# Performance work log

Measured on AMD Instinct MI355X. Metric: run time of the kernel, lower is better.

## Reference

```python
"""Hybrid post-norm (DeepNorm) diffusion backbone over a flattened latent grid with a context prefix.

Layers alternate token mixers (layer i uses mixer i mod 2), each followed by a SwiGLU FFN:
  mixer 0: 2-D neighbourhood attention (min(8,ROWS) x 16 clamped window, learned per-head 2-D
           relative-position bias) where latent queries also see all context keys in the same softmax;
  mixer 1: multi-scale centred mean pooling (windows 2/4/8/16 on four channel groups, minus the
           token), per-group linear map and per-channel scale; context pooled as its own sequence.
Every sub-layer: x <- LayerNorm(alpha * x + gate * f(x * (1 + scale) + shift)), with (shift, scale, gate)
from SiLU(c) (latent) or SiLU(c_ctx) (context) through the layer's adaLN linear map.

Inputs:  x (BATCH, SEQ, D_MODEL), c (BATCH, D_MODEL), ctx (BATCH, CTX_LEN, D_MODEL), c_ctx (D_MODEL,)
         plus per-layer parameters (see setup_inputs).
Output:  latent stream (BATCH, SEQ, D_MODEL).
"""
import jax, jax.numpy as jnp
from jax import lax
import numpy as np

D_MODEL = 2048
BATCH = 4
SEQ = 4096
DEPTH = 4

CTX_LEN = 256
GRID_W = 64
N_MIXERS = 2
N_HEADS = 16
HEAD_DIM = D_MODEL // N_HEADS
WIN_ROWS = 8
WIN_COLS = 16
Q_COLS = 16
K_COLS = Q_COLS + WIN_COLS
POOL_WINDOWS = (2, 4, 8, 16)
N_POOL_GROUPS = len(POOL_WINDOWS)
POOL_GROUP = D_MODEL // N_POOL_GROUPS
D_FF = -(-8 * D_MODEL // (3 * 256)) * 256
N_ADA = 6
LN_EPS = 1e-5
DN_ALPHA = (2 * DEPTH) ** 0.25
DN_BETA = (8 * DEPTH) ** -0.25
N_NA_LAYERS = len([i for i in range(DEPTH) if i % N_MIXERS == 0])
N_POOL_LAYERS = DEPTH - N_NA_LAYERS


def layer_norm(x, g, b):
    xf = x.astype(jnp.float32)
    mu = xf.mean(-1, keepdims=True)
    var = jnp.square(xf - mu).mean(-1, keepdims=True)
    y = (xf - mu) * lax.rsqrt(var + LN_EPS) * g.astype(jnp.float32) + b.astype(jnp.float32)
    return y.astype(x.dtype)


def ada_params(cond, w, b):
    return jnp.split(jax.nn.silu(cond) @ w + b, N_ADA, axis=-1)


def modulate(x, shift, scale):
    return x * (1 + scale) + shift


def split_heads(t):
    return t.reshape(*t.shape[:-1], N_HEADS, HEAD_DIM)


def neighbourhood_attention(q, k, v, k_ctx, v_ctx, rpb):
    B, L = q.shape[0], q.shape[1]
    rows = L // GRID_W
    kr = min(WIN_ROWS, rows)
    n_cb = GRID_W // Q_COLS
    scale = HEAD_DIM ** -0.5
    q_col = np.arange(GRID_W).reshape(n_cb, Q_COLS)
    win_start = np.clip(q_col - WIN_COLS // 2, 0, GRID_W - WIN_COLS)
    band_start = np.clip(np.arange(n_cb) * Q_COLS - WIN_COLS // 2, 0, GRID_W - K_COLS)
    key_col_np = band_start[:, None] + np.arange(K_COLS)
    kc = key_col_np[:, None, :]
    col_ok = (kc >= win_start[:, :, None]) & (kc < win_start[:, :, None] + WIN_COLS)
    col_ok = jnp.asarray(col_ok)[:, :, None, :]
    dc_idx = jnp.asarray(np.clip(kc - q_col[:, :, None] + WIN_COLS - 1, 0, 2 * WIN_COLS - 2))[:, :, None, :]
    key_col = jnp.asarray(key_col_np)
    qg = q.reshape(B, rows, GRID_W, N_HEADS, HEAD_DIM)
    kg = k.reshape(B, rows, GRID_W, N_HEADS, HEAD_DIM)
    vg = v.reshape(B, rows, GRID_W, N_HEADS, HEAD_DIM)
    n_win = kr * K_COLS

    def row_block(r):
        r0 = jnp.clip(r - kr // 2, 0, rows - kr)
        q_blk = lax.dynamic_index_in_dim(qg, r, axis=1, keepdims=False).reshape(B, n_cb, Q_COLS, N_HEADS, HEAD_DIM)
        k_blk = lax.dynamic_slice_in_dim(kg, r0, kr, axis=1)[:, :, key_col]
        v_blk = lax.dynamic_slice_in_dim(vg, r0, kr, axis=1)[:, :, key_col]
        dr_idx = (r0 + jnp.arange(kr) - r + WIN_ROWS - 1)[None, None, :, None]
        bias = rpb[:, dr_idx, dc_idx]
        s_win = jnp.einsum('bjqhd,brjkhd->bhjqrk', q_blk, k_blk).astype(jnp.float32) * scale
        s_win = jnp.where(col_ok, s_win + bias.astype(jnp.float32), -jnp.inf)
        s_win = s_win.reshape(B, N_HEADS, n_cb, Q_COLS, n_win)
        s_ctx = jnp.einsum('bjqhd,bchd->bhjqc', q_blk, k_ctx).astype(jnp.float32) * scale
        p = jax.nn.softmax(jnp.concatenate([s_win, s_ctx], axis=-1), axis=-1).astype(v.dtype)
        p_win = p[..., :n_win].reshape(B, N_HEADS, n_cb, Q_COLS, kr, K_COLS)
        p_ctx = p[..., n_win:]
        o = (jnp.einsum('bhjqrk,brjkhd->bjqhd', p_win, v_blk)
             + jnp.einsum('bhjqc,bchd->bjqhd', p_ctx, v_ctx))
        return o.reshape(B, GRID_W, D_MODEL)

    o = lax.map(row_block, jnp.arange(rows))
    return jnp.moveaxis(o, 0, 1).reshape(B, L, D_MODEL)


def context_attention(q_ctx, k_ctx, v_ctx):
    B, C = q_ctx.shape[0], q_ctx.shape[1]
    s = jnp.einsum('bqhd,bkhd->bhqk', q_ctx, k_ctx).astype(jnp.float32) * HEAD_DIM ** -0.5
    p = jax.nn.softmax(s, axis=-1).astype(v_ctx.dtype)
    return jnp.einsum('bhqk,bkhd->bqhd', p, v_ctx).reshape(B, C, D_MODEL)


def multiscale_pool(h, w_pool, scale):
    B, L, _ = h.shape
    hf = h.astype(jnp.float32)
    csum = jnp.concatenate([jnp.zeros_like(hf[:, :1]), lax.cumsum(hf, axis=1)], axis=1)
    t = np.arange(L)
    groups = []
    for g, w in enumerate(POOL_WINDOWS):
        lo = np.clip(t - w // 2, 0, L)
        hi = np.clip(t - w // 2 + w, 0, L)
        sl = slice(g * POOL_GROUP, (g + 1) * POOL_GROUP)
        cg = csum[..., sl]
        mean = (cg[:, hi] - cg[:, lo]) / jnp.asarray(hi - lo, dtype=jnp.float32)[:, None]
        groups.append(mean - hf[..., sl])
    pooled = jnp.stack(groups, axis=2).astype(h.dtype)
    y = jnp.einsum('blgc,gcd->blgd', pooled, w_pool).reshape(B, L, D_MODEL)
    return y * scale


def swiglu(h, w_in, w_out):
    gate, up = jnp.split(h @ w_in, 2, axis=-1)
    return (jax.nn.silu(gate) * up) @ w_out


def setup_inputs(seed: int = 0) -> dict:
    key = jax.random.key(seed)
    ks = jax.random.split(key, 20)
    f32 = jnp.float32

    def nrm(k, shape, s):
        return jax.random.normal(k, shape, f32) * s

    v_scale = jnp.concatenate([jnp.ones((2 * D_MODEL,), f32), jnp.full((D_MODEL,), DN_BETA, f32)])
    return {
        "x": nrm(ks[0], (BATCH, SEQ, D_MODEL), 1.0),
        "c": nrm(ks[1], (BATCH, D_MODEL), 1.0),
        "ctx": nrm(ks[2], (BATCH, CTX_LEN, D_MODEL), 1.0),
        "c_ctx": nrm(ks[3], (D_MODEL,), 1.0),
        "ada_w": nrm(ks[4], (DEPTH, D_MODEL, N_ADA * D_MODEL), 0.5 * D_MODEL ** -0.5),
        "ada_b": nrm(ks[5], (DEPTH, N_ADA * D_MODEL), 0.02),
        "ln_mix_g": 1.0 + nrm(ks[6], (DEPTH, D_MODEL), 0.02),
        "ln_mix_b": nrm(ks[7], (DEPTH, D_MODEL), 0.02),
        "ln_ffn_g": 1.0 + nrm(ks[8], (DEPTH, D_MODEL), 0.02),
        "ln_ffn_b": nrm(ks[9], (DEPTH, D_MODEL), 0.02),
        "na_w_qkv": nrm(ks[10], (N_NA_LAYERS, D_MODEL, 3 * D_MODEL), D_MODEL ** -0.5) * v_scale,
        "na_w_o": nrm(ks[11], (N_NA_LAYERS, D_MODEL, D_MODEL), DN_BETA * D_MODEL ** -0.5),
        "na_rpb": nrm(ks[12], (N_NA_LAYERS, N_HEADS, 2 * WIN_ROWS - 1, 2 * WIN_COLS - 1), 0.1),
        "pool_w": nrm(ks[13], (N_POOL_LAYERS, N_POOL_GROUPS, POOL_GROUP, POOL_GROUP), DN_BETA * POOL_GROUP ** -0.5),
        "pool_scale": 1.0 + nrm(ks[14], (N_POOL_LAYERS, D_MODEL), 0.05),
        "ffn_w_in": nrm(ks[15], (DEPTH, D_MODEL, 2 * D_FF), D_MODEL ** -0.5),
        "ffn_w_out": nrm(ks[16], (DEPTH, D_FF, D_MODEL), DN_BETA * D_FF ** -0.5),
    }


def reference(x, c, ctx, c_ctx, ada_w, ada_b, ln_mix_g, ln_mix_b, ln_ffn_g, ln_ffn_b,
              na_w_qkv, na_w_o, na_rpb, pool_w, pool_scale, ffn_w_in, ffn_w_out):
    last_na = max(i for i in range(DEPTH) if i % N_MIXERS == 0)
    xc = ctx
    for i in range(DEPTH):
        use_na = i % N_MIXERS == 0
        j = i // N_MIXERS
        update_ctx = i < last_na
        sh1, sc1, g1, sh2, sc2, g2 = [m[:, None, :] for m in ada_params(c, ada_w[i], ada_b[i])]
        h = modulate(x, sh1, sc1)
        if update_ctx or use_na:
            csh1, csc1, cg1, csh2, csc2, cg2 = ada_params(c_ctx, ada_w[i], ada_b[i])
            hc = modulate(xc, csh1, csc1)
        if use_na:
            w_qkv = na_w_qkv[j]
            q, k, v = [split_heads(t) for t in jnp.split(h @ w_qkv, 3, axis=-1)]
            k_c, v_c = [split_heads(t) for t in jnp.split(hc @ w_qkv[:, D_MODEL:], 2, axis=-1)]
            y = neighbourhood_attention(q, k, v, k_c, v_c, na_rpb[j]) @ na_w_o[j]
            if update_ctx:
                q_c = split_heads(hc @ w_qkv[:, :D_MODEL])
                yc = context_attention(q_c, k_c, v_c) @ na_w_o[j]
        else:
            y = multiscale_pool(h, pool_w[j], pool_scale[j])
            if update_ctx:
                yc = multiscale_pool(hc, pool_w[j], pool_scale[j])
        x = layer_norm(DN_ALPHA * x + g1 * y, ln_mix_g[i], ln_mix_b[i])
        x = layer_norm(DN_ALPHA * x + g2 * swiglu(modulate(x, sh2, sc2), ffn_w_in[i], ffn_w_out[i]),
                       ln_ffn_g[i], ln_ffn_b[i])
        if update_ctx:
            xc = layer_norm(DN_ALPHA * xc + cg1 * yc, ln_mix_g[i], ln_mix_b[i])
            xc = layer_norm(DN_ALPHA * xc + cg2 * swiglu(modulate(xc, csh2, csc2), ffn_w_in[i], ffn_w_out[i]),
                            ln_ffn_g[i], ln_ffn_b[i])
    return x
```

## Files before the change

### kernel.hip

```cpp
#include <hip/hip_runtime.h>
#include <cstdio>
#include <cstdint>

#ifndef MK_ONE_LAUNCH
#define MK_ONE_LAUNCH 1
#endif

namespace pg8 {
#define PG8_LAS __attribute__((address_space(3)))
typedef unsigned short bf16_t;
typedef short bf16x8 __attribute__((ext_vector_type(8)));
typedef float f32x4 __attribute__((ext_vector_type(4)));
typedef unsigned u32x4 __attribute__((ext_vector_type(4)));
constexpr int BM = 256, BK = 64, HALF = 128, HTB = HALF * BK * 2  , STAGE_BYTES = 8 * HTB, NXCD = 8, WGM = 8;

__host__ __device__ __forceinline__ int lds_byte(int r, int c) { const int st = (r >> 4) * 2 + (c >> 5), rr = r & 15, cc = c & 31, ob = rr * 64 + cc * 2; return st * 1024 + (ob ^ (((ob >> 9) & 1) << 5)); }
__host__ __device__ __forceinline__ void stage_rc(int b, int& R, int& C) { const int st = b / 1024, sb = b % 1024, swz = sb ^ (((sb >> 9) & 1) << 5); R = (st >> 1) * 16 + swz / 64; C = (st & 1) * 32 + (swz % 64) / 2; }
__host__ __device__ __forceinline__ int perm32(int rho) { const int n = rho >> 4, i = rho & 15; return 8 * (i >> 2) + 4 * n + (i & 3); }

__device__ __forceinline__ int opaque_v(int v) { asm volatile("" : "+v"(v)); return v; }
struct Unit { int pm, pn; };
struct Gemm { const bf16_t* A; const bf16_t* Bt; int M, N, K, lda, ldb, grp_pn, grp_k; };

struct StaticOrder {
    int nM, nN, nwg, G, c;
    __host__ __device__ void init(int M, int N, int G_, int c_) { nM = M / BM; nN = N / BM; nwg = nM * nN; G = G_; c = c_; }
    __host__ __device__ bool next(int i, Unit& u) const {
        const long L = (long)i * G + c; if (L >= nwg) return false;
        int wgid = (int)L; { const int q = nwg / NXCD, r = nwg % NXCD, xcd = wgid % NXCD, off = wgid / NXCD; wgid = (xcd < r ? xcd * (q + 1) : r * (q + 1) + (xcd - r) * q) + off; }
        const int nig = WGM * nN, gid = wgid / nig, fm = gid * WGM, gsz = (nM - fm) < WGM ? (nM - fm) : WGM;
        u.pm = fm + ((wgid % nig) % gsz); u.pn = (wgid % nig) / gsz; return true;
    }
    __device__ __forceinline__ void a_ready(const Unit&) const {}
    __device__ __forceinline__ void done(const Unit&) const {}
};

__device__ __forceinline__ unsigned cvt_pk_bf16(float lo, float hi) { unsigned r; asm volatile("v_cvt_pk_bf16_f32 %0, %1, %2" : "=v"(r) : "v"(lo), "v"(hi)); return r; }

struct EpiBf16 {
    static constexpr bool PERM = true, AFTER_DRAIN = false;
    bf16_t* O; int ldc;
    __device__ __forceinline__ void operator()(const f32x4 (&acc)[2][2][4][2], const Unit& u, int wr, int wc, int fr, int fq) const {
        const int row0 = u.pm * BM + wr * 64 + fr; const int col0 = u.pn * BM + wc * 32 + 8 * fq;
#pragma unroll
        for (int ai = 0; ai < 2; ++ai)
#pragma unroll
            for (int m = 0; m < 4; ++m) { bf16_t* rowp = O + (size_t)(row0 + ai * HALF + m * 16) * ldc + col0;
#pragma unroll
                for (int bj = 0; bj < 2; ++bj) { const f32x4 v0 = acc[ai][bj][m][0], v1 = acc[ai][bj][m][1];
                    u32x4 w; w.x = cvt_pk_bf16(v0[0], v0[1]); w.y = cvt_pk_bf16(v0[2], v0[3]); w.z = cvt_pk_bf16(v1[0], v1[1]); w.w = cvt_pk_bf16(v1[2], v1[3]);
                    *(u32x4*)(rowp + bj * HALF) = w; } }
    }
};
struct EpiSwiGLU {
    static constexpr bool PERM = true, AFTER_DRAIN = false;
    bf16_t* O; int ldc;
    __device__ __forceinline__ float act(float g, float u) const { return g * u * __builtin_amdgcn_rcpf(1.0f + __builtin_amdgcn_exp2f(g * -1.44269504089f)); }
    __device__ __forceinline__ void operator()(const f32x4 (&acc)[2][2][4][2], const Unit& u, int wr, int wc, int fr, int fq) const {
        const int row0 = u.pm * BM + wr * 64 + fr; const int col0 = u.pn * HALF + wc * 32 + 8 * fq;
#pragma unroll
        for (int ai = 0; ai < 2; ++ai)
#pragma unroll
            for (int m = 0; m < 4; ++m) { bf16_t* rowp = O + (size_t)(row0 + ai * HALF + m * 16) * ldc + col0;
                const f32x4 g0 = acc[ai][0][m][0], g1 = acc[ai][0][m][1], u0 = acc[ai][1][m][0], u1 = acc[ai][1][m][1];
                u32x4 w; w.x = cvt_pk_bf16(act(g0[0], u0[0]), act(g0[1], u0[1])); w.y = cvt_pk_bf16(act(g0[2], u0[2]), act(g0[3], u0[3]));
                w.z = cvt_pk_bf16(act(g1[0], u1[0]), act(g1[1], u1[1])); w.w = cvt_pk_bf16(act(g1[2], u1[2]), act(g1[3], u1[3]));
                *(u32x4*)rowp = w; }
    }
};
struct EpiRes {
    static constexpr bool PERM = false, AFTER_DRAIN = false;
    float* X; float* Xo; int ldx; const float* gate; int gate_stride; const float* colscale; float alpha;
    __device__ __forceinline__ void operator()(const f32x4 (&acc)[2][2][4][2], const Unit& u, int wr, int wc, int fr, int fq) const {
        const int row0 = u.pm * BM + wr * 64 + fr, col0 = u.pn * BM + wc * 32 + 4 * fq;
        const int cond = u.pm < 64 ? (u.pm >> 4) : 4;
        const float* gp = gate + (size_t)cond * gate_stride + col0;
        f32x4 gv[2][2];
#pragma unroll
        for (int bj = 0; bj < 2; ++bj)
#pragma unroll
            for (int n = 0; n < 2; ++n) { gv[bj][n] = *(const f32x4*)(gp + bj * HALF + n * 16); if (colscale) gv[bj][n] = gv[bj][n] * *(const f32x4*)(colscale + col0 + bj * HALF + n * 16); }
#pragma unroll
        for (int ai = 0; ai < 2; ++ai)
#pragma unroll
            for (int m = 0; m < 4; ++m) { const size_t ro = (size_t)(row0 + ai * HALF + m * 16) * ldx + col0; const float* rowp = X + ro; float* rowo = Xo + ro;
#pragma unroll
                for (int bj = 0; bj < 2; ++bj)
#pragma unroll
                    for (int n = 0; n < 2; ++n) { const f32x4 xv = *(const f32x4*)(rowp + bj * HALF + n * 16); *(f32x4*)(rowo + bj * HALF + n * 16) = xv * alpha + gv[bj][n] * acc[ai][bj][m][n]; }
                asm volatile("" ::: "memory"); }
    }
};

template <class Epi, class Sched, bool ALIGN_EPI = false, bool SP2 = false>
__device__ __forceinline__ void gemm_phase(PG8_LAS unsigned char* lds, const Gemm g, const Sched& S, const Epi& E) {
    const int tid = opaque_v(threadIdx.x), wid = __builtin_amdgcn_readfirstlane(tid >> 6), lane = tid & 63, wr = wid >> 2, wc = wid & 3, fr = lane & 15, fq = lane >> 4;
    const int K = g.K, nt = K / BK;
    unsigned voffA[2], voffB[2];
#pragma unroll
    for (int i = 0; i < 2; ++i) { int R, C; stage_rc(tid * 16 + i * 8192, R, C); const int Rb = Epi::PERM ? ((R & ~31) + perm32(R & 31)) : R;
        voffA[i] = (unsigned)(R * g.lda + C) * 2u; voffB[i] = (unsigned)(Rb * g.ldb + C) * 2u; }
    const size_t kstep = (size_t)(BK * 2);
    const size_t hstepA = (size_t)HALF * g.lda * 2, hstepB = (size_t)HALF * g.ldb * 2;
    const size_t tstepA = 2 * hstepA, tstepB = 2 * hstepB;
    const unsigned ldsw = (unsigned)wid * 1024u;
    const int aoff = lds_byte(wr * 64 + fr, fq * 8), boff = lds_byte(wc * 32 + fr, fq * 8);
#define PG8_SA(b, h) (((b) * 2 + (h)) * HTB)
#define PG8_SB(b, h) ((4 + (b) * 2 + (h)) * HTB)
#define PG8_STAGE(bufoff, gbase, voff) do { _Pragma("unroll") for (int _i = 0; _i < 2; ++_i) \
        __builtin_amdgcn_global_load_lds((const unsigned*)((const char*)(gbase) + (voff)[_i]), (PG8_LAS unsigned*)(lds + (bufoff) + ldsw + _i * 8192), 16, 0, 0); } while (0)
#define PG8_LDA(dst, b, h) do { _Pragma("unroll") for (int m = 0; m < 4; ++m) _Pragma("unroll") for (int k = 0; k < 2; ++k) dst[m][k] = *(const PG8_LAS bf16x8*)(lds + PG8_SA(b, h) + aoff + m * 2048 + k * 1024); } while (0)
#define PG8_LDB(dst, b, h) do { _Pragma("unroll") for (int n = 0; n < 2; ++n) _Pragma("unroll") for (int k = 0; k < 2; ++k) dst[n][k] = *(const PG8_LAS bf16x8*)(lds + PG8_SB(b, h) + boff + n * 2048 + k * 1024); } while (0)
#define PG8_MMA(ai, bj, At, Bt) do { __builtin_amdgcn_s_setprio(1); _Pragma("unroll") for (int m = 0; m < 4; ++m) _Pragma("unroll") for (int n = 0; n < 2; ++n) _Pragma("unroll") for (int k = 0; k < 2; ++k) \
        acc[ai][bj][m][n] = __builtin_amdgcn_mfma_f32_16x16x32_bf16(Bt[n][k], At[m][k], acc[ai][bj][m][n], 0, 0, 0); __builtin_amdgcn_s_setprio(0); } while (0)
#define PG8_WAIT_V(n) asm volatile("s_waitcnt vmcnt(" #n ")" ::: "memory")
#define PG8_WAIT_L(n) asm volatile("s_waitcnt lgkmcnt(" #n ")" ::: "memory")
#define PG8_BAR __builtin_amdgcn_s_barrier()
#define PG8_SCHED __builtin_amdgcn_sched_barrier(0)
#define PG8_AOF(u) ((size_t)(u).pm * tstepA + (g.grp_pn ? (size_t)((u).pn / g.grp_pn) * (size_t)g.grp_k * 2 : (size_t)0))
    Unit cur, nxt; int ui = 0;
    if (!S.next(0, cur)) return;
    f32x4 acc[2][2][4][2];
#pragma unroll
    for (int a = 0; a < 2; ++a)
#pragma unroll
        for (int b = 0; b < 2; ++b)
#pragma unroll
            for (int m = 0; m < 4; ++m)
#pragma unroll
                for (int n = 0; n < 2; ++n) acc[a][b][m][n] = (f32x4){0.f, 0.f, 0.f, 0.f};
    bf16x8 At[4][2], B0[2][2], B1[2][2];
    const char* cA = (const char*)g.A + PG8_AOF(cur); const char* cB = (const char*)g.Bt + (size_t)cur.pn * tstepB;
    S.a_ready(cur);
    if constexpr (SP2) {
        PG8_STAGE(PG8_SB(0, 0), cB, voffB); PG8_STAGE(PG8_SB(0, 1), cB + hstepB, voffB); PG8_STAGE(PG8_SA(0, 0), cA, voffA); PG8_STAGE(PG8_SA(0, 1), cA + hstepA, voffA);
        if (wr == 1) PG8_BAR;
        PG8_WAIT_V(2); PG8_BAR;
        PG8_STAGE(PG8_SB(1, 0), cB + kstep, voffB); PG8_STAGE(PG8_SA(1, 0), cA + kstep, voffA); PG8_STAGE(PG8_SB(1, 1), cB + hstepB + kstep, voffB);
        PG8_WAIT_V(6); PG8_BAR;
    } else {
        PG8_STAGE(PG8_SB(0, 0), cB, voffB); PG8_STAGE(PG8_SA(0, 0), cA, voffA); PG8_STAGE(PG8_SB(0, 1), cB + hstepB, voffB); PG8_STAGE(PG8_SA(0, 1), cA + hstepA, voffA);
        if (wr == 1) PG8_BAR;
        PG8_WAIT_V(4); PG8_BAR;
        PG8_STAGE(PG8_SB(1, 0), cB + kstep, voffB); PG8_STAGE(PG8_SA(1, 0), cA + kstep, voffA); PG8_STAGE(PG8_SB(1, 1), cB + hstepB + kstep, voffB);
        PG8_WAIT_V(6); PG8_BAR;
    }
    for (;;) {
        const bool has_next = S.next(ui + 1, nxt);
        const char* nA = has_next ? (const char*)g.A + PG8_AOF(nxt) : cA; const char* nB = has_next ? (const char*)g.Bt + (size_t)nxt.pn * tstepB : cB;
        for (int t = 0; t < nt; t += 2) {
            const bool last = (t == nt - 2);
            const char* a1 = cA + (size_t)(t + 1) * kstep;
            const char* a2 = last ? nA : cA + (size_t)(t + 2) * kstep; const char* b2 = last ? nB : cB + (size_t)(t + 2) * kstep;
            const char* a3 = a2 + kstep; const char* b3 = b2 + kstep;
            if (last && has_next) S.a_ready(nxt);
            if constexpr (SP2) {
            PG8_LDB(B0, 0, 0); PG8_LDB(B1, 0, 1); PG8_SCHED; PG8_LDA(At, 0, 0); PG8_STAGE(PG8_SA(1, 1), a1 + hstepA, voffA);
            PG8_WAIT_V(8); PG8_WAIT_L(0); PG8_BAR; PG8_MMA(0, 0, At, B0); PG8_MMA(0, 1, At, B1); PG8_BAR; PG8_SCHED;
            PG8_LDA(At, 0, 1); PG8_STAGE(PG8_SB(0, 0), b2, voffB); PG8_STAGE(PG8_SB(0, 1), b2 + hstepB, voffB); PG8_STAGE(PG8_SA(0, 0), a2, voffA);
            PG8_WAIT_V(8); PG8_WAIT_L(0); PG8_BAR; PG8_MMA(1, 0, At, B0); PG8_MMA(1, 1, At, B1); PG8_BAR; PG8_SCHED;
            PG8_LDB(B0, 1, 0); PG8_LDB(B1, 1, 1); PG8_SCHED; PG8_LDA(At, 1, 0); PG8_STAGE(PG8_SA(0, 1), a2 + hstepA, voffA);
            PG8_WAIT_V(8); PG8_WAIT_L(0); PG8_BAR; PG8_MMA(0, 0, At, B0); PG8_MMA(0, 1, At, B1); PG8_BAR; PG8_SCHED;
            PG8_LDA(At, 1, 1); PG8_STAGE(PG8_SB(1, 0), b3, voffB); PG8_STAGE(PG8_SB(1, 1), b3 + hstepB, voffB); PG8_STAGE(PG8_SA(1, 0), a3, voffA);
            PG8_WAIT_V(8); PG8_WAIT_L(0); PG8_BAR; PG8_MMA(1, 0, At, B0); PG8_MMA(1, 1, At, B1); PG8_BAR; PG8_SCHED;
            } else {
            PG8_LDB(B0, 0, 0); PG8_SCHED; PG8_LDA(At, 0, 0); PG8_STAGE(PG8_SA(1, 1), a1 + hstepA, voffA);
            PG8_WAIT_L(8); PG8_BAR; PG8_WAIT_L(0); PG8_MMA(0, 0, At, B0); PG8_BAR; PG8_SCHED;
            PG8_LDB(B1, 0, 1); PG8_STAGE(PG8_SB(0, 0), b2, voffB);
            PG8_BAR; PG8_WAIT_L(0); PG8_MMA(0, 1, At, B1); PG8_BAR;
            PG8_LDA(At, 0, 1); PG8_STAGE(PG8_SA(0, 0), a2, voffA);
            PG8_BAR; PG8_WAIT_L(0); PG8_MMA(1, 0, At, B0); PG8_BAR; PG8_SCHED;
            PG8_STAGE(PG8_SB(0, 1), b2 + hstepB, voffB);
            PG8_WAIT_V(6); PG8_BAR; PG8_MMA(1, 1, At, B1); PG8_BAR;
            PG8_LDB(B0, 1, 0); PG8_SCHED; PG8_LDA(At, 1, 0); PG8_STAGE(PG8_SA(0, 1), a2 + hstepA, voffA);
            PG8_WAIT_L(8); PG8_BAR; PG8_WAIT_L(0); PG8_MMA(0, 0, At, B0); PG8_BAR; PG8_SCHED;
            PG8_LDB(B1, 1, 1); PG8_STAGE(PG8_SB(1, 0), b3, voffB);
            PG8_BAR; PG8_WAIT_L(0); PG8_MMA(0, 1, At, B1); PG8_BAR;
            PG8_LDA(At, 1, 1); PG8_STAGE(PG8_SA(1, 0), a3, voffA);
            PG8_BAR; PG8_WAIT_L(0); PG8_MMA(1, 0, At, B0); PG8_BAR; PG8_SCHED;
            PG8_STAGE(PG8_SB(1, 1), b3 + hstepB, voffB);
            PG8_WAIT_V(6); PG8_BAR; PG8_MMA(1, 1, At, B1); PG8_BAR;
            }
        }
        if constexpr (ALIGN_EPI) { if (wr == 0) PG8_BAR; }
        if constexpr (!Epi::AFTER_DRAIN) { E(acc, cur, wr, wc, fr, fq); S.done(cur); }
        if (!has_next) break;
#pragma unroll
        for (int a = 0; a < 2; ++a)
#pragma unroll
            for (int b = 0; b < 2; ++b)
#pragma unroll
                for (int m = 0; m < 4; ++m)
#pragma unroll
                    for (int n = 0; n < 2; ++n) acc[a][b][m][n] = (f32x4){0.f, 0.f, 0.f, 0.f};
        cur = nxt; cA = nA; cB = nB; ++ui;
        if constexpr (ALIGN_EPI) { if (wr == 1) PG8_BAR; }
    }
    PG8_WAIT_V(0);
    if constexpr (!ALIGN_EPI) { if (wr == 0) PG8_BAR; }
    PG8_BAR;
#undef PG8_AOF
#undef PG8_SA
#undef PG8_SB
#undef PG8_STAGE
#undef PG8_LDA
#undef PG8_LDB
#undef PG8_MMA
#undef PG8_WAIT_V
#undef PG8_WAIT_L
#undef PG8_BAR
#undef PG8_SCHED
}
}

constexpr int NWAVES = 8;
constexpr int D = 2048, BATCH = 4, SEQ = 4096, DEPTH = 4, CTXL = 256, GRIDW = 64, NH = 16, HD = 128;
constexpr int DFF = 5632, NADA = 6;
constexpr int ML = BATCH * SEQ;
constexpr int MC = BATCH * CTXL;
constexpr int MR = ML + MC;
constexpr int NCOND = BATCH + 1;
constexpr int ADAW = NADA * D;
constexpr float LN_EPS = 1e-5f;
constexpr float DN_ALPHA = 1.6817928305074290f;
constexpr float ATT_SCALE = 0.08838834764831845f;
constexpr int KSPLIT = 32;

constexpr size_t MiB = 1u << 20;
constexpr size_t WS_CTL = 0, CTL_ZERO_BYTES = 1 * MiB;
constexpr size_t WS_ADA = 1 * MiB;
constexpr size_t WS_PART = 2 * MiB;
constexpr size_t WS_WQKV = 34 * MiB;
constexpr size_t WS_WO = 82 * MiB;
constexpr size_t WS_WPOOL = 98 * MiB;
constexpr size_t WS_WIN = 102 * MiB;
constexpr size_t WS_WOUT = 278 * MiB;
constexpr size_t WS_X = 366 * MiB;
constexpr size_t WS_H = 502 * MiB;
constexpr size_t WS_QKV = 570 * MiB;
constexpr size_t WS_O = 774 * MiB;
constexpr size_t WS_ACT = 842 * MiB;
constexpr size_t WS_DUMX = 1030 * MiB;
constexpr size_t WS_DUMH = 1166 * MiB;
// ... 40 lines not shown
__device__ __forceinline__ XcdBarrier xcd_barrier_post(unsigned* bar, volatile LAS unsigned* st) {
    XcdBarrier b; b.bar = bar; b.x = xb_xcc_id(); b.st = st;
    if (threadIdx.x == 0) (void)xb_add(&bar[XB_XCNT(b.x)], 1u);
    return b;
}
__device__ __forceinline__ void xcd_barrier_complete(unsigned* bar, unsigned x, unsigned& nloc, unsigned& nx) {
    const unsigned G = gridDim.x * gridDim.y * gridDim.z;
    unsigned sum, cnt, mine, sp = 0u;
    for (;;) {
        sum = 0u; cnt = 0u; mine = 0u;
#pragma unroll
        for (unsigned j = 0; j < 16; ++j) { const unsigned c = xb_ld(&bar[XB_XCNT(j)]); sum += c; cnt += (c > 0u) ? 1u : 0u; mine = (j == x) ? c : mine; }
        if (sum == G) break;
        __builtin_amdgcn_s_sleep(1);
        if ((++sp & 255u) == 0u) { if (xb_ld(&bar[XB_TMO])) break; if (sp > XB_SPIN_CAP) { atomicAdd(&bar[XB_TMO], 1u); break; } }
    }
    nloc = mine > 0u ? mine : 1u; nx = cnt > 0u ? cnt : 1u;
}
__device__ __forceinline__ void xcd_barrier(const XcdBarrier& b) {
    asm volatile("s_waitcnt vmcnt(0)" ::: "memory");
    __syncthreads();
    if (threadIdx.x == 0) {
        unsigned* bar = b.bar;
        __builtin_amdgcn_s_waitcnt(0);
        unsigned nloc = b.st[0], nx = b.st[1];
        if (nloc == 0u) { xcd_barrier_complete(bar, b.x, nloc, nx); b.st[0] = nloc; b.st[1] = nx; }
        const unsigned old = xb_add(&bar[XB_XSUB(b.x)], 1u);
        const unsigned gen = old / nloc;
        if (old + 1u == (gen + 1u) * nloc) {
            __builtin_amdgcn_fence(__ATOMIC_RELEASE, "agent");
            asm volatile("s_waitcnt vmcnt(0)" ::: "memory");
            const unsigned og = xb_add(&bar[XB_TOP], 1u);
            const unsigned tg = og / nx;
            if (og + 1u == (tg + 1u) * nx) xb_add(&bar[XB_TOPGEN], 1u);
            else XB_SPIN(xb_ld(&bar[XB_TOPGEN]) == tg, bar);
            __builtin_amdgcn_fence(__ATOMIC_ACQUIRE, "agent");
            xb_add(&bar[XB_XGEN(b.x)], 1u);
            asm volatile("s_waitcnt vmcnt(0)" ::: "memory");
        } else {
            XB_SPIN(xb_ld(&bar[XB_XGEN(b.x)]) == gen, bar);
            __builtin_amdgcn_fence(__ATOMIC_ACQUIRE, "agent");
            asm volatile("s_waitcnt vmcnt(0)" ::: "memory");
        }
    }
    __syncthreads();
}

struct Args {
    const float *x, *c, *ctx, *c_ctx, *ada_w, *ada_b, *ln_mix_g, *ln_mix_b, *ln_ffn_g, *ln_ffn_b, *na_w_qkv, *na_w_o, *na_rpb, *pool_w, *pool_scale, *ffn_w_in, *ffn_w_out;
    float* out; unsigned char* ws; int ph_lo, ph_hi;
};
struct Frame {
    LAS unsigned char* lds;
    volatile LAS unsigned* MISC;
    gu32* ctl;
    int tid, lane, wave;
    int vcu, G;
};

__device__ __forceinline__ float wave_sum(float v) {
#pragma unroll
    for (int o = 1; o < 64; o <<= 1) v += __shfl_xor(v, o);
    return v;
}
__device__ __forceinline__ float silu_f(float v) { return v / (1.0f + __expf(-v)); }

__device__ __forceinline__ void transpose_item(const float* W, int N, bf16* WT, int ldt, int drow0, LAS float* scr, int k0, int n0, int lane) {
#pragma unroll 8
    for (int i = 0; i < 32; ++i) { const int kk = 2 * i + (lane >> 5); scr[kk * 33 + (lane & 31)] = W[(size_t)(k0 + kk) * N + n0 + (lane & 31)]; }
    LDS_WAIT(); asm volatile("" ::: "memory");
    const int c = lane & 7;
#pragma unroll
    for (int j = 0; j < 4; ++j) { const int n = (lane >> 3) + 8 * j; const LAS float* s = scr + (8 * c) * 33 + n;
        v4u o; o.x = pk2(s[0 * 33], s[1 * 33]); o.y = pk2(s[2 * 33], s[3 * 33]); o.z = pk2(s[4 * 33], s[5 * 33]); o.w = pk2(s[6 * 33], s[7 * 33]);
        *(GAS v4u*)(WT + (size_t)(drow0 + n) * ldt + k0 + 8 * c) = o; }
    LDS_WAIT(); asm volatile("" ::: "memory");
}

__device__ __forceinline__ void p_convert_weights(Frame F, const Args& a) {
    F.tid = pg8::opaque_v(F.tid); F.lane = F.tid & 63;
    LAS float* scr = (LAS float*)(F.lds + RING_OFF + F.wave * 16384);
    const int gw = F.vcu * NWAVES + F.wave, NGW = F.G * NWAVES;
    unsigned char* ws = a.ws;
    constexpr int I_QKV = (D / 64) * (3 * D / 32), I_O = (D / 64) * (D / 32), I_POOL = (512 / 64) * (512 / 32), I_IN = (D / 64) * (2 * DFF / 32), I_OUT = (DFF / 64) * (D / 32);
    constexpr int T_QKV = 2 * I_QKV, T_O = 2 * I_O, T_POOL = 8 * I_POOL, T_IN = 4 * I_IN, T_OUT = 4 * I_OUT;
    constexpr int NITEMS = T_QKV + T_O + T_POOL + T_IN + T_OUT;
    for (int it = gw; it < NITEMS; it += NGW) {
        int r = it;
        if (r < T_QKV) { const int j = r / I_QKV, q = r % I_QKV, nblk = 3 * D / 32, kb = q / nblk, nb = q % nblk;
            transpose_item(a.na_w_qkv + (size_t)j * D * 3 * D, 3 * D, (bf16*)(ws + WS_WQKV) + (size_t)j * 3 * D * D, D, 32 * nb, scr, 64 * kb, 32 * nb, F.lane); continue; } r -= T_QKV;
        if (r < T_O) { const int j = r / I_O, q = r % I_O, nblk = D / 32, kb = q / nblk, nb = q % nblk;
            transpose_item(a.na_w_o + (size_t)j * D * D, D, (bf16*)(ws + WS_WO) + (size_t)j * D * D, D, 32 * nb, scr, 64 * kb, 32 * nb, F.lane); continue; } r -= T_O;
        if (r < T_POOL) { const int jg = r / I_POOL, q = r % I_POOL, nblk = 512 / 32, kb = q / nblk, nb = q % nblk;
            transpose_item(a.pool_w + (size_t)jg * 512 * 512, 512, (bf16*)(ws + WS_WPOOL) + (size_t)(jg >> 2) * D * 512, 512, (jg & 3) * 512 + 32 * nb, scr, 64 * kb, 32 * nb, F.lane); continue; } r -= T_POOL;
        if (r < T_IN) { const int l = r / I_IN, q = r % I_IN, nblk = 2 * DFF / 32, kb = q / nblk, nb = q % nblk; const int n0 = 32 * nb, bj = n0 / DFF, jj = n0 % DFF;
            transpose_item(a.ffn_w_in + (size_t)l * D * 2 * DFF, 2 * DFF, (bf16*)(ws + WS_WIN) + (size_t)l * 2 * DFF * D, D, 256 * (jj / 128) + 128 * bj + (jj % 128), scr, 64 * kb, n0, F.lane); continue; } r -= T_IN;
        { const int l = r / I_OUT, q = r % I_OUT, nblk = D / 32, kb = q / nblk, nb = q % nblk;
            transpose_item(a.ffn_w_out + (size_t)l * DFF * D, D, (bf16*)(ws + WS_WOUT) + (size_t)l * D * DFF, DFF, 32 * nb, scr, 64 * kb, 32 * nb, F.lane); }
    }
}
__device__ __forceinline__ void p_copy_x(Frame F, const Args& a) {
    F.tid = pg8::opaque_v(F.tid); F.lane = F.tid & 63;
    float* X = (float*)(a.ws + WS_X);
    const size_t n4l = (size_t)ML * D / 4, n4c = (size_t)MC * D / 4, stride = (size_t)F.G * 512;
    const f32x4* s0 = (const f32x4*)a.x; const f32x4* s1 = (const f32x4*)a.ctx; f32x4* d = (f32x4*)X;
    for (size_t i = (size_t)F.vcu * 512 + F.tid; i < n4l + n4c; i += stride) d[i] = i < n4l ? s0[i] : s1[i - n4l];
}
__device__ __forceinline__ void p_ada_partial(Frame F, const Args& a) {
    F.tid = pg8::opaque_v(F.tid); F.lane = F.tid & 63;
    LAS float* sc = (LAS float*)(F.lds + RING_OFF);
    float* PART = (float*)(a.ws + WS_PART);
    constexpr int NCC = ADAW / 2048, NITEMS = DEPTH * NCC * KSPLIT;
    for (int it = F.vcu; it < NITEMS; it += F.G) {
        const int kc = it % KSPLIT, cc = (it / KSPLIT) % NCC, l = it / (KSPLIT * NCC);
        __syncthreads();
        if (F.tid < NCOND * 64) { const int i = F.tid >> 6, k = kc * 64 + (F.tid & 63); const float v = i < BATCH ? a.c[i * D + k] : a.c_ctx[k]; sc[F.tid] = silu_f(v); }
        __syncthreads();
        const float* wp = a.ada_w + ((size_t)l * D + kc * 64) * ADAW + cc * 2048 + 4 * F.tid;
        f32x4 acc[NCOND];
#pragma unroll
        for (int i = 0; i < NCOND; ++i) acc[i] = (f32x4){0.f, 0.f, 0.f, 0.f};
#pragma unroll 8
        for (int k = 0; k < 64; ++k) { const f32x4 w = *(const f32x4*)(wp + (size_t)k * ADAW);
#pragma unroll
            for (int i = 0; i < NCOND; ++i) acc[i] += w * sc[i * 64 + k]; }
#pragma unroll
        for (int i = 0; i < NCOND; ++i) *(f32x4*)(PART + (((size_t)kc * DEPTH + l) * NCOND + i) * ADAW + cc * 2048 + 4 * F.tid) = acc[i];
    }
}
__device__ __forceinline__ void p_ada_reduce(Frame F, const Args& a) {
    F.tid = pg8::opaque_v(F.tid); F.lane = F.tid & 63;
    const float* PART = (const float*)(a.ws + WS_PART); float* ADA = (float*)(a.ws + WS_ADA);
    constexpr int N4 = DEPTH * NCOND * ADAW / 4;
    for (int i = F.vcu * 512 + F.tid; i < N4; i += F.G * 512) {
        const int col4 = i % (ADAW / 4), l = i / (NCOND * ADAW / 4);
        f32x4 s = *(const f32x4*)(a.ada_b + (size_t)l * ADAW + 4 * col4);
        for (int kc = 0; kc < KSPLIT; ++kc) s += *(const f32x4*)(PART + (size_t)kc * DEPTH * NCOND * ADAW + 4 * (size_t)i);
        *(f32x4*)(ADA + 4 * (size_t)i) = s;
    }
}
__device__ __forceinline__ void p_modulate(Frame F, const Args& a, int nrows, const float* ada_l, int sh_off, int sc_off) {
    F.tid = pg8::opaque_v(F.tid); F.lane = F.tid & 63;
    const float* X = (const float*)(a.ws + WS_X); bf16* H = (bf16*)(a.ws + WS_H);
    const int gw = F.vcu * NWAVES + F.wave, NGW = F.G * NWAVES;
    for (int r = gw; r < nrows; r += NGW) {
        const int cond = r < ML ? r / SEQ : BATCH; const float* ap = ada_l + (size_t)cond * ADAW;
#pragma unroll
        for (int j = 0; j < 8; ++j) { const int col = 4 * F.lane + 256 * j; const f32x4 v = *(const f32x4*)(X + (size_t)r * D + col), sh = *(const f32x4*)(ap + sh_off + col), sc = *(const f32x4*)(ap + sc_off + col);
            const f32x4 h = v * (sc + 1.0f) + sh; v2u o; o.x = pk2(h[0], h[1]); o.y = pk2(h[2], h[3]); *(v2u*)(H + (size_t)r * D + col) = o; }
    }
}
__device__ __forceinline__ void p_layernorm(Frame F, const Args& a, int nrows, const float* g, const float* b, float* outp, bf16* H, const float* ada_n, int sh_off, int sc_off) {
    F.tid = pg8::opaque_v(F.tid); F.lane = F.tid & 63;
    float* X = (float*)(a.ws + WS_X);
    const int gw = F.vcu * NWAVES + F.wave, NGW = F.G * NWAVES;
    for (int r = gw; r < nrows; r += NGW) {
        f32x4 v[8]; float s = 0.f;
#pragma unroll
        for (int j = 0; j < 8; ++j) { v[j] = *(const f32x4*)(X + (size_t)r * D + 4 * F.lane + 256 * j); s += (v[j][0] + v[j][1]) + (v[j][2] + v[j][3]); }
        const float mean = wave_sum(s) * (1.f / D); float s2 = 0.f;
#pragma unroll
        for (int j = 0; j < 8; ++j) { v[j] = v[j] - mean; s2 += (v[j][0] * v[j][0] + v[j][1] * v[j][1]) + (v[j][2] * v[j][2] + v[j][3] * v[j][3]); }
        const float rstd = 1.f / sqrtf(wave_sum(s2) * (1.f / D) + LN_EPS);
        const int cond = r < ML ? r / SEQ : BATCH;
#pragma unroll
        for (int j = 0; j < 8; ++j) { const int col = 4 * F.lane + 256 * j; const f32x4 y = v[j] * rstd * *(const f32x4*)(g + col) + *(const f32x4*)(b + col);
            *(f32x4*)(outp + (size_t)r * D + col) = y;
            if (ada_n) { const float* ap = ada_n + (size_t)cond * ADAW; const f32x4 h = y * (*(const f32x4*)(ap + sc_off + col) + 1.0f) + *(const f32x4*)(ap + sh_off + col);
                v2u o; o.x = pk2(h[0], h[1]); o.y = pk2(h[2], h[3]); *(v2u*)(H + (size_t)r * D + col) = o; } }
    }
}
__device__ __forceinline__ void p_pool(Frame F, const Args& a, int nrows, const float* ada_l) {
    F.tid = pg8::opaque_v(F.tid); F.lane = F.tid & 63;
    const float* X = (const float*)(a.ws + WS_X); bf16* P = (bf16*)(a.ws + WS_O);
    const int gw = F.vcu * NWAVES + F.wave, NGW = F.G * NWAVES;
    for (int r = gw; r < nrows; r += NGW) {
        int base, t, L, cond;
        if (r < ML) { cond = r / SEQ; base = cond * SEQ; t = r - base; L = SEQ; } else { const int q = r - ML; cond = BATCH; base = ML + (q / CTXL) * CTXL; t = q % CTXL; L = CTXL; }
        const float* ap = ada_l + (size_t)cond * ADAW + D;
#pragma unroll
        for (int j = 0; j < 8; ++j) { const int col = 4 * F.lane + 256 * j; const int w = 2 << (j >> 1);
            int lo = t - w / 2, hi = lo + w; lo = lo < 0 ? 0 : lo; hi = hi > L ? L : hi;
            f32x4 s = (f32x4){0.f, 0.f, 0.f, 0.f};
            for (int tt = lo; tt < hi; ++tt) s += *(const f32x4*)(X + (size_t)(base + tt) * D + col);
            const f32x4 xv = *(const f32x4*)(X + (size_t)r * D + col), sc = *(const f32x4*)(ap + col);
            const f32x4 p = (s * (1.0f / (float)(hi - lo)) - xv) * (sc + 1.0f);
            v2u o; o.x = pk2(p[0], p[1]); o.y = pk2(p[2], p[3]); *(v2u*)(P + (size_t)r * D + col) = o; }
    }
}

#define ATT_CHUNK(KEYPTR_EXPR, VALID_EXPR, BIAS_EXPR) do { \
    float s_[4]; v4u kk_[4][4]; \
    _Pragma("unroll") for (int e = 0; e < 4; ++e) { const bf16* kp_ = (KEYPTR_EXPR); _Pragma("unroll") for (int i = 0; i < 4; ++i) kk_[e][i] = *(const v4u*)(kp_ + 8 * i); } \
    _Pragma("unroll") for (int e = 0; e < 4; ++e) { float d_ = 0.f; \
        _Pragma("unroll") for (int i = 0; i < 4; ++i) { const v4u w_ = kk_[e][i]; \
            d_ += qf[8 * i + 0] * bf_lo(w_.x) + qf[8 * i + 1] * bf_hi(w_.x) + qf[8 * i + 2] * bf_lo(w_.y) + qf[8 * i + 3] * bf_hi(w_.y) \
                + qf[8 * i + 4] * bf_lo(w_.z) + qf[8 * i + 5] * bf_hi(w_.z) + qf[8 * i + 6] * bf_lo(w_.w) + qf[8 * i + 7] * bf_hi(w_.w); } \
        d_ += __shfl_xor(d_, 1); d_ += __shfl_xor(d_, 2); \
        s_[e] = (VALID_EXPR) ? d_ + (BIAS_EXPR) : -1e30f; } \
    const float cm_ = fmaxf(fmaxf(s_[0], s_[1]), fmaxf(s_[2], s_[3])); const float mn_ = fmaxf(m, cm_); const float rs_ = __expf(m - mn_); m = mn_; l *= rs_; \
    _Pragma("unroll") for (int i = 0; i < 32; ++i) acc[i] *= rs_; \
    _Pragma("unroll") for (int e = 0; e < 4; ++e) { const float p_ = (s_[e] > -1e29f) ? __expf(s_[e] - m) : 0.f; l += p_; const bf16* vp_ = (KEYPTR_EXPR) + D; \
        _Pragma("unroll") for (int i = 0; i < 4; ++i) { const v4u w_ = *(const v4u*)(vp_ + 8 * i); \
            acc[8 * i + 0] += p_ * bf_lo(w_.x); acc[8 * i + 1] += p_ * bf_hi(w_.x); acc[8 * i + 2] += p_ * bf_lo(w_.y); acc[8 * i + 3] += p_ * bf_hi(w_.y); \
            acc[8 * i + 4] += p_ * bf_lo(w_.z); acc[8 * i + 5] += p_ * bf_hi(w_.z); acc[8 * i + 6] += p_ * bf_lo(w_.w); acc[8 * i + 7] += p_ * bf_hi(w_.w); } } \
} while (0)

__device__ __forceinline__ void p_attention_valu(Frame F, const Args& a, const float* rpb, bool ctx_queries) {
    F.tid = pg8::opaque_v(F.tid); F.lane = F.tid & 63;
    const bf16* QKV = (const bf16*)(a.ws + WS_QKV); bf16* O = (bf16*)(a.ws + WS_O);
    const int gw = F.vcu * NWAVES + F.wave, NGW = F.G * NWAVES;
    const int q = F.lane >> 2, ds = F.lane & 3;
    constexpr int N_LAT = BATCH * 64 * 4 * NH, N_CTX = BATCH * (CTXL / 16) * NH;
    const int ntot = N_LAT + (ctx_queries ? N_CTX : 0);
    for (int u = gw; u < ntot; u += NGW) {
        const bool lat = u < N_LAT; int b, h, qrow, r = 0, j = 0, r0 = 0;
        if (lat) { h = u & 15; int t = u >> 4; j = t & 3; t >>= 2; r = t & 63; b = t >> 6; qrow = b * SEQ + r * GRIDW + j * 16 + q; r0 = r - 4; r0 = r0 < 0 ? 0 : (r0 > 56 ? 56 : r0); }
        else { int t = u - N_LAT; h = t & 15; t >>= 4; const int qb = t & 15; b = t >> 4; qrow = ML + b * CTXL + qb * 16 + q; }
        float qf[32], acc[32];
        { const bf16* qp = QKV + (size_t)qrow * (3 * D) + h * HD + ds * 32;
#pragma unroll
          for (int i = 0; i < 4; ++i) { const v4u w = *(const v4u*)(qp + 8 * i);
              qf[8 * i + 0] = bf_lo(w.x) * ATT_SCALE; qf[8 * i + 1] = bf_hi(w.x) * ATT_SCALE; qf[8 * i + 2] = bf_lo(w.y) * ATT_SCALE; qf[8 * i + 3] = bf_hi(w.y) * ATT_SCALE;
              qf[8 * i + 4] = bf_lo(w.z) * ATT_SCALE; qf[8 * i + 5] = bf_hi(w.z) * ATT_SCALE; qf[8 * i + 6] = bf_lo(w.w) * ATT_SCALE; qf[8 * i + 7] = bf_hi(w.w) * ATT_SCALE; } }
#pragma unroll
        for (int i = 0; i < 32; ++i) acc[i] = 0.f;
        float m = -1e30f, l = 0.f;
        const bf16* kc_base = QKV + (size_t)(ML + b * CTXL) * (3 * D) + D + h * HD + ds * 32;
        for (int k0 = 0; k0 < CTXL; k0 += 4) { ATT_CHUNK(kc_base + (size_t)(k0 + e) * (3 * D), true, 0.f); }
        if (lat) {
            const int qcol = j * 16 + q; int wst = qcol - 8; wst = wst < 0 ? 0 : (wst > 48 ? 48 : wst);
            int bs = j * 16 - 8; bs = bs < 0 ? 0 : (bs > 32 ? 32 : bs);
            const float* rp = rpb + (size_t)h * 15 * 31;
            for (int i = 0; i < 8; ++i) {
                const bf16* krow = QKV + (size_t)(b * SEQ + (r0 + i) * GRIDW + bs) * (3 * D) + D + h * HD + ds * 32;
                const float* rpi = rp + (r0 + i - r + 7) * 31;
                for (int c4 = 0; c4 < 32; c4 += 4) {
#define ATT_KC (bs + c4 + e)
#define ATT_DC (ATT_KC - qcol + 15)
                    ATT_CHUNK(krow + (size_t)(c4 + e) * (3 * D), (ATT_KC >= wst && ATT_KC < wst + 16), rpi[ATT_DC < 0 ? 0 : (ATT_DC > 30 ? 30 : ATT_DC)]);
#undef ATT_KC
#undef ATT_DC
                }
            }
        }
        const float inv = 1.0f / l;
        bf16* op = O + (size_t)qrow * D + h * HD + ds * 32;
#pragma unroll
        for (int i = 0; i < 4; ++i) { v4u w; w.x = pk2(acc[8 * i + 0] * inv, acc[8 * i + 1] * inv); w.y = pk2(acc[8 * i + 2] * inv, acc[8 * i + 3] * inv);
            w.z = pk2(acc[8 * i + 4] * inv, acc[8 * i + 5] * inv); w.w = pk2(acc[8 * i + 6] * inv, acc[8 * i + 7] * inv); *(v4u*)(op + 8 * i) = w; }
    }
}

typedef short att_s4 __attribute__((ext_vector_type(4)));
typedef short att_s8 __attribute__((ext_vector_type(8)));
constexpr int ATT_TAB_OFF = 65536;
__device__ __forceinline__ void p_attention_mfma(Frame F, const Args& a, const float* rpb, bool ctx_queries) {
    F.tid = pg8::opaque_v(F.tid); F.lane = F.tid & 63;
    const bf16* QKV = (const bf16*)(a.ws + WS_QKV); bf16* O = (bf16*)(a.ws + WS_O);
    LAS unsigned char* lds = F.lds + RING_OFF;
    LAS float* tab = (LAS float*)(lds + ATT_TAB_OFF);
    const int tid = F.tid, lane = F.lane, wave = F.wave, i16 = lane & 15, g = lane >> 4;
    constexpr int NU_LAT = BATCH * NH * 32, NU_CTX = BATCH * NH * 2;
    constexpr float L2E = 1.44269504089f, C1 = ATT_SCALE * L2E;
    const int nu = NU_LAT + (ctx_queries ? NU_CTX : 0);
    const int ch = tid & 15, key0 = tid >> 4;
    const int kw = key0 * 256 + ((ch ^ (key0 & 15)) * 16), vw = 16384 + key0 * 256 + (((ch >> 1) ^ (key0 & 7)) * 32) + (ch & 1) * 16;
    for (int u = F.vcu; u < nu; u += F.G) {
        const bool lat = u < NU_LAT;
        int b, h, qrow, r_w = 0, j = 0, kr_lo = 0, nlat = 0;
        if (lat) { const int rp = u & 31; h = (u >> 5) & 15; b = u >> 9; r_w = 2 * rp + (wave >> 2); j = wave & 3; qrow = b * SEQ + r_w * GRIDW + j * 16 + i16;
            int lo = 2 * rp - 4; lo = lo < 0 ? 0 : (lo > 56 ? 56 : lo); int hi = 2 * rp - 3; hi = hi < 0 ? 0 : (hi > 56 ? 56 : hi); kr_lo = lo; nlat = hi + 8 - lo; }
        else { const int t = u - NU_LAT; h = (t >> 1) & 15; b = t >> 5; qrow = ML + b * CTXL + (t & 1) * 128 + wave * 16 + i16; }
        int r0w = r_w - 4; r0w = r0w < 0 ? 0 : (r0w > 56 ? 56 : r0w);
        const int ntiles = nlat + CTXL / 64;
        const size_t hoff = (size_t)h * HD + ch * 8;
        __syncthreads();
        if (lat && tid < 15 * 31) tab[tid] = rpb[(size_t)h * 15 * 31 + tid] * L2E;
        att_s8 qf[4];
        { const bf16* qp = QKV + (size_t)qrow * (3 * D) + h * HD + 8 * g;
#pragma unroll
          for (int st = 0; st < 4; ++st) qf[st] = *(const att_s8*)(qp + 32 * st); }
        f32x4 o[8];
#pragma unroll
        for (int dt = 0; dt < 8; ++dt) o[dt] = (f32x4){0.f, 0.f, 0.f, 0.f};
        float m = -1e30f, lsum = 0.f;
        const int qcol = j * 16 + i16; int wst = qcol - 8; wst = wst < 0 ? 0 : (wst > 48 ? 48 : wst);
        int bs = j * 16 - 8; bs = bs < 0 ? 0 : (bs > 32 ? 32 : bs);
        const int rel = bs + 4 * g - wst, dcb = bs + 4 * g - qcol + 15;
        v4u stg[4];
#define ATT_ROW0(t) ((t) < nlat ? (size_t)(b * SEQ + (kr_lo + (t)) * GRIDW) : (size_t)(ML + b * CTXL + ((t) - nlat) * 64))
#define ATT_LOAD(t) do { const bf16* src_ = QKV + (ATT_ROW0(t) + key0) * (3 * D) + D + hoff; \
            stg[0] = *(const v4u*)src_; stg[1] = *(const v4u*)(src_ + (size_t)32 * 3 * D); stg[2] = *(const v4u*)(src_ + D); stg[3] = *(const v4u*)(src_ + (size_t)32 * 3 * D + D); } while (0)
#define ATT_WRITE(buf) do { LAS unsigned char* d_ = lds + (buf) * 32768; *(LAS v4u*)(d_ + kw) = stg[0]; *(LAS v4u*)(d_ + kw + 8192) = stg[1]; *(LAS v4u*)(d_ + vw) = stg[2]; *(LAS v4u*)(d_ + vw + 8192) = stg[3]; } while (0)
        ATT_LOAD(0); ATT_WRITE(0);
        __syncthreads();
        for (int t = 0; t < ntiles; ++t) {
            if (t + 1 < ntiles) ATT_LOAD(t + 1);
            const bool tl = t < nlat; const int kr = kr_lo + t;
            const bool active = !tl || (kr >= r0w && kr <= r0w + 7);
            if (active) {
                LAS unsigned char* kb = lds + (t & 1) * 32768;
                const int nst = tl ? 1 : 2;
                for (int st = 0; st < nst; ++st) {
                    const int koff = tl ? bs : 32 * st;
                    f32x4 s0 = (f32x4){0.f, 0.f, 0.f, 0.f}, s1 = (f32x4){0.f, 0.f, 0.f, 0.f};
                    { const int key = koff + i16, sw = key & 15; LAS unsigned char* kp = kb + key * 256;
#pragma unroll
                      for (int sp = 0; sp < 4; ++sp) { const int off = ((4 * sp + g) ^ sw) * 16;
                          const att_s8 k0 = *(LAS att_s8*)(kp + off), k1 = *(LAS att_s8*)(kp + 4096 + off);
                          s0 = __builtin_amdgcn_mfma_f32_16x16x32_bf16(k0, qf[sp], s0, 0, 0, 0); s1 = __builtin_amdgcn_mfma_f32_16x16x32_bf16(k1, qf[sp], s1, 0, 0, 0); } }
                    float tv[8]; float tmax = -1e30f;
                    if (tl) { LAS float* tr = tab + (kr - r_w + 7) * 31;
#pragma unroll
                        for (int e = 0; e < 8; ++e) { const int x = (e >> 2) * 16 + (e & 3); const bool valid = (unsigned)(rel + x) < 16u; int dc = dcb + x; dc = dc < 0 ? 0 : (dc > 30 ? 30 : dc);
                            const float sv = (e < 4 ? s0[e & 3] : s1[e & 3]) * C1 + tr[dc]; tv[e] = valid ? sv : -1e30f; tmax = fmaxf(tmax, tv[e]); } }
                    else {
#pragma unroll
                        for (int e = 0; e < 8; ++e) { tv[e] = (e < 4 ? s0[e & 3] : s1[e & 3]) * C1; tmax = fmaxf(tmax, tv[e]); } }
                    tmax = fmaxf(tmax, __shfl_xor(tmax, 16)); tmax = fmaxf(tmax, __shfl_xor(tmax, 32));
                    const float mn = fmaxf(m, tmax);
                    if (!__all(mn == m)) { const float al = __builtin_amdgcn_exp2f(m - mn); lsum *= al;
#pragma unroll
                        for (int dt = 0; dt < 8; ++dt) o[dt] = o[dt] * al; }
                    m = mn;
                    float p[8];
#pragma unroll
                    for (int e = 0; e < 8; ++e) { p[e] = tv[e] > -1e29f ? __builtin_amdgcn_exp2f(tv[e] - m) : 0.f; lsum += p[e]; }
                    union { att_s8 v; unsigned w[4]; } pf;
                    pf.w[0] = pg8::cvt_pk_bf16(p[0], p[1]); pf.w[1] = pg8::cvt_pk_bf16(p[2], p[3]); pf.w[2] = pg8::cvt_pk_bf16(p[4], p[5]); pf.w[3] = pg8::cvt_pk_bf16(p[6], p[7]);
                    { const int swv = 4 * (g & 1) + (i16 >> 2); LAS unsigned char* vp = kb + 16384 + (koff + 4 * g + (i16 >> 2)) * 256 + (i16 & 3) * 8;
#pragma unroll
                      for (int dt = 0; dt < 8; ++dt) { const int off = (dt ^ swv) * 32;
                          const att_s4 va = __builtin_amdgcn_ds_read_tr16_b64_v4i16((LAS att_s4*)(vp + off)), vb = __builtin_amdgcn_ds_read_tr16_b64_v4i16((LAS att_s4*)(vp + 4096 + off));
                          const att_s8 vf = __builtin_shufflevector(va, vb, 0, 1, 2, 3, 4, 5, 6, 7);
                          o[dt] = __builtin_amdgcn_mfma_f32_16x16x32_bf16(vf, pf.v, o[dt], 0, 0, 0); } }
                }
            }
            if (t + 1 < ntiles) ATT_WRITE((t + 1) & 1);
            __syncthreads();
        }
#undef ATT_ROW0
#undef ATT_LOAD
// ... 131 lines not shown
```

Measured before the change: 7.147 ms.

## Use sliding-window sums for pooling, block rows in layernorm, batch residual epilogue loads

The pooling phase now gives each wave a run of 32 rows within one channel group. It keeps a running window sum that adds the entering row and subtracts the leaving one, instead of re-summing up to 16 rows per token. Layernorm assigns each wave a contiguous block of rows, prefetches the next row, and hoists gamma/beta plus the folded adaLN modulation so they load once per condition change. The residual GEMM epilogue issues all X loads for a half-tile before any stores, to overlap memory latency. Risks: incremental sums change float rounding slightly, the pool path assumes nrows is a multiple of 32, and contiguous layernorm blocks can leave load imbalance.

```diff
diff --git a/kernel.hip b/kernel.hip
--- a/kernel.hip
+++ b/kernel.hip
@@ -81,14 +81,21 @@
 #pragma unroll
             for (int n = 0; n < 2; ++n) { gv[bj][n] = *(const f32x4*)(gp + bj * HALF + n * 16); if (colscale) gv[bj][n] = gv[bj][n] * *(const f32x4*)(colscale + col0 + bj * HALF + n * 16); }
 #pragma unroll
-        for (int ai = 0; ai < 2; ++ai)
-#pragma unroll
-            for (int m = 0; m < 4; ++m) { const size_t ro = (size_t)(row0 + ai * HALF + m * 16) * ldx + col0; const float* rowp = X + ro; float* rowo = Xo + ro;
+        for (int ai = 0; ai < 2; ++ai) {
+            f32x4 xv[4][2][2];
+#pragma unroll
+            for (int m = 0; m < 4; ++m) { const float* rowp = X + (size_t)(row0 + ai * HALF + m * 16) * ldx + col0;
 #pragma unroll
                 for (int bj = 0; bj < 2; ++bj)
 #pragma unroll
-                    for (int n = 0; n < 2; ++n) { const f32x4 xv = *(const f32x4*)(rowp + bj * HALF + n * 16); *(f32x4*)(rowo + bj * HALF + n * 16) = xv * alpha + gv[bj][n] * acc[ai][bj][m][n]; }
-                asm volatile("" ::: "memory"); }
+                    for (int n = 0; n < 2; ++n) xv[m][bj][n] = *(const f32x4*)(rowp + bj * HALF + n * 16); }
+#pragma unroll
+            for (int m = 0; m < 4; ++m) { float* rowo = Xo + (size_t)(row0 + ai * HALF + m * 16) * ldx + col0;
+#pragma unroll
+                for (int bj = 0; bj < 2; ++bj)
+#pragma unroll
+                    for (int n = 0; n < 2; ++n) *(f32x4*)(rowo + bj * HALF + n * 16) = xv[m][bj][n] * alpha + gv[bj][n] * acc[ai][bj][m][n]; }
+            asm volatile("" ::: "memory"); }
     }
 };
 
@@ -435,43 +442,65 @@
 }
 __device__ __forceinline__ void p_layernorm(Frame F, const Args& a, int nrows, const float* g, const float* b, float* outp, bf16* H, const float* ada_n, int sh_off, int sc_off) {
     F.tid = pg8::opaque_v(F.tid); F.lane = F.tid & 63;
-    float* X = (float*)(a.ws + WS_X);
+    const float* X = (const float*)(a.ws + WS_X);
     const int gw = F.vcu * NWAVES + F.wave, NGW = F.G * NWAVES;
-    for (int r = gw; r < nrows; r += NGW) {
+    const int per = (nrows + NGW - 1) / NGW; const int r_lo = gw * per; int r_hi = r_lo + per; r_hi = r_hi > nrows ? nrows : r_hi;
+    if (r_lo >= r_hi) return;
+    f32x4 gv[8], bv[8], hg[8], hb[8];
+#pragma unroll
+    for (int j = 0; j < 8; ++j) { const int col = 4 * F.lane + 256 * j; gv[j] = *(const f32x4*)(g + col); bv[j] = *(const f32x4*)(b + col); hg[j] = gv[j]; hb[j] = bv[j]; }
+    int cond_cur = -1;
+    f32x4 nx[8];
+#pragma unroll
+    for (int j = 0; j < 8; ++j) nx[j] = *(const f32x4*)(X + (size_t)r_lo * D + 4 * F.lane + 256 * j);
+    for (int r = r_lo; r < r_hi; ++r) {
         f32x4 v[8]; float s = 0.f;
 #pragma unroll
-        for (int j = 0; j < 8; ++j) { v[j] = *(const f32x4*)(X + (size_t)r * D + 4 * F.lane + 256 * j); s += (v[j][0] + v[j][1]) + (v[j][2] + v[j][3]); }
+        for (int j = 0; j < 8; ++j) { v[j] = nx[j]; s += (v[j][0] + v[j][1]) + (v[j][2] + v[j][3]); }
+        if (r + 1 < r_hi) {
+#pragma unroll
+            for (int j = 0; j < 8; ++j) nx[j] = *(const f32x4*)(X + (size_t)(r + 1) * D + 4 * F.lane + 256 * j); }
+        const int cond = r < ML ? r / SEQ : BATCH;
+        if (ada_n && cond != cond_cur) { cond_cur = cond; const float* ap = ada_n + (size_t)cond * ADAW;
+#pragma unroll
+            for (int j = 0; j < 8; ++j) { const int col = 4 * F.lane + 256 * j; const f32x4 sc1 = *(const f32x4*)(ap + sc_off + col) + 1.0f, sh = *(const f32x4*)(ap + sh_off + col); hg[j] = gv[j] * sc1; hb[j] = bv[j] * sc1 + sh; } }
         const float mean = wave_sum(s) * (1.f / D); float s2 = 0.f;
 #pragma unroll
         for (int j = 0; j < 8; ++j) { v[j] = v[j] - mean; s2 += (v[j][0] * v[j][0] + v[j][1] * v[j][1]) + (v[j][2] * v[j][2] + v[j][3] * v[j][3]); }
         const float rstd = 1.f / sqrtf(wave_sum(s2) * (1.f / D) + LN_EPS);
-        const int cond = r < ML ? r / SEQ : BATCH;
-#pragma unroll
-        for (int j = 0; j < 8; ++j) { const int col = 4 * F.lane + 256 * j; const f32x4 y = v[j] * rstd * *(const f32x4*)(g + col) + *(const f32x4*)(b + col);
-            *(f32x4*)(outp + (size_t)r * D + col) = y;
-            if (ada_n) { const float* ap = ada_n + (size_t)cond * ADAW; const f32x4 h = y * (*(const f32x4*)(ap + sc_off + col) + 1.0f) + *(const f32x4*)(ap + sh_off + col);
-                v2u o; o.x = pk2(h[0], h[1]); o.y = pk2(h[2], h[3]); *(v2u*)(H + (size_t)r * D + col) = o; } }
+#pragma unroll
+        for (int j = 0; j < 8; ++j) { const int col = 4 * F.lane + 256 * j; const f32x4 yh = v[j] * rstd;
+            *(f32x4*)(outp + (size_t)r * D + col) = yh * gv[j] + bv[j];
+            if (ada_n) { const f32x4 h = yh * hg[j] + hb[j]; v2u o; o.x = pk2(h[0], h[1]); o.y = pk2(h[2], h[3]); *(v2u*)(H + (size_t)r * D + col) = o; } }
     }
 }
 __device__ __forceinline__ void p_pool(Frame F, const Args& a, int nrows, const float* ada_l) {
     F.tid = pg8::opaque_v(F.tid); F.lane = F.tid & 63;
     const float* X = (const float*)(a.ws + WS_X); bf16* P = (bf16*)(a.ws + WS_O);
     const int gw = F.vcu * NWAVES + F.wave, NGW = F.G * NWAVES;
-    for (int r = gw; r < nrows; r += NGW) {
-        int base, t, L, cond;
-        if (r < ML) { cond = r / SEQ; base = cond * SEQ; t = r - base; L = SEQ; } else { const int q = r - ML; cond = BATCH; base = ML + (q / CTXL) * CTXL; t = q % CTXL; L = CTXL; }
-        const float* ap = ada_l + (size_t)cond * ADAW + D;
-#pragma unroll
-        for (int j = 0; j < 8; ++j) { const int col = 4 * F.lane + 256 * j; const int w = 2 << (j >> 1);
-            int lo = t - w / 2, hi = lo + w; lo = lo < 0 ? 0 : lo; hi = hi > L ? L : hi;
-            f32x4 s = (f32x4){0.f, 0.f, 0.f, 0.f};
-            for (int tt = lo; tt < hi; ++tt) s += *(const f32x4*)(X + (size_t)(base + tt) * D + col);
-            const f32x4 xv = *(const f32x4*)(X + (size_t)r * D + col), sc = *(const f32x4*)(ap + col);
-            const f32x4 p = (s * (1.0f / (float)(hi - lo)) - xv) * (sc + 1.0f);
-            v2u o; o.x = pk2(p[0], p[1]); o.y = pk2(p[2], p[3]); *(v2u*)(P + (size_t)r * D + col) = o; }
-    }
-}
-
+    constexpr int RUN = 32;
+    const int nitems = (nrows / RUN) * 8;
+    for (int it = gw; it < nitems; it += NGW) {
+        const int cs = it & 7, r0 = (it >> 3) * RUN;
+        int base, t0, L, cond;
+        if (r0 < ML) { cond = r0 / SEQ; base = cond * SEQ; t0 = r0 - base; L = SEQ; } else { const int q = r0 - ML; cond = BATCH; base = ML + (q / CTXL) * CTXL; t0 = q % CTXL; L = CTXL; }
+        const int col = cs * 256 + 4 * F.lane; const int w = 2 << (cs >> 1), hw = w >> 1;
+        const f32x4 sc1 = *(const f32x4*)(ada_l + (size_t)cond * ADAW + D + col) + 1.0f;
+        const float* xb = X + (size_t)base * D + col;
+        int lo = t0 - hw, hi = lo + w; lo = lo < 0 ? 0 : lo; hi = hi > L ? L : hi;
+        f32x4 s = (f32x4){0.f, 0.f, 0.f, 0.f};
+        for (int tt = lo; tt < hi; ++tt) s += *(const f32x4*)(xb + (size_t)tt * D);
+#pragma unroll 4
+        for (int i = 0; i < RUN; ++i) { const int t = t0 + i;
+            int l2 = t - hw, h2 = l2 + w; const int lo_c = l2 < 0 ? 0 : l2, hi_c = h2 > L ? L : h2;
+            const f32x4 xv = *(const f32x4*)(xb + (size_t)t * D);
+            const f32x4 p = (s * (1.0f / (float)(hi_c - lo_c)) - xv) * sc1;
+            v2u o; o.x = pk2(p[0], p[1]); o.y = pk2(p[2], p[3]); *(v2u*)(P + (size_t)(base + t) * D + col) = o;
+            if (h2 < L) s += *(const f32x4*)(xb + (size_t)h2 * D);
+            if (l2 >= 0) s -= *(const f32x4*)(xb + (size_t)l2 * D);
+        }
+    }
+}
 #define ATT_CHUNK(KEYPTR_EXPR, VALID_EXPR, BIAS_EXPR) do { \
     float s_[4]; v4u kk_[4][4]; \
     _Pragma("unroll") for (int e = 0; e < 4; ++e) { const bf16* kp_ = (KEYPTR_EXPR); _Pragma("unroll") for (int i = 0; i < 4; ++i) kk_[e][i] = *(const v4u*)(kp_ + 8 * i); } \
```

Measured after the change: 6.744 ms. 1.06x faster.
